# Kernel tuning notes

Hardware: AMD Instinct MI355X
Metric: run time of the kernel (lower is better)

Reference implementation:

```python
"""Hybrid streaming-encoder trunk: 2 interleaved layers with post-LN DeepNorm residuals and Hymba-style meta tokens.

Layer i uses token mixer (i mod 2): layer 0 is a multi-scale causal pooling mixer (PoolFormer style), layer 1 is
forgetting attention (FoX). Each token mixer is followed by a dense SwiGLU FFN. Every sub-layer is applied as
h <- LayerNorm(alpha * h + sublayer(h)).

Inputs:
  x           (BATCH, SEQ, D_MODEL)                    frame features
  meta_tokens (N_META, D_MODEL)                        learned prefix tokens
  pool_w      (N_POOL_LAYERS, N_POOL_GROUPS, C, C)     per-group linear maps, C = D_MODEL / 4
  pool_scale  (N_POOL_LAYERS, D_MODEL)                 per-channel scale
  fox_w_in    (N_FOX_LAYERS, D_MODEL, 3*D_MODEL + N_HEADS)  single combined q/k/v/forget projection
  fox_b_f     (N_FOX_LAYERS, N_HEADS)                  forget-gate bias
  fox_w_o     (N_FOX_LAYERS, D_MODEL, D_MODEL)         attention output projection
  ffn_w_gate, ffn_w_up (DEPTH, D_MODEL, D_FF); ffn_w_down (DEPTH, D_FF, D_MODEL)
  ln_g, ln_b  (DEPTH, 2, D_MODEL)                      post-norm gains / biases (after mixer, after FFN)
Output: (BATCH, SEQ, D_MODEL); the meta-token positions are dropped.
"""
import jax, jax.numpy as jnp
from jax import lax

D_MODEL = 1024
BATCH = 8
SEQ = 4096
DEPTH = 2

CHUNK = 64
Q_BLOCK = 2 * CHUNK
N_META = 16
N_MIXERS = 2
POOL_WINDOWS = (2, 4, 8, 16)
N_POOL_GROUPS = len(POOL_WINDOWS)
POOL_GROUP = D_MODEL // N_POOL_GROUPS
MAX_WINDOW = max(POOL_WINDOWS)
N_HEADS = 16
HEAD_DIM = D_MODEL // N_HEADS
D_FF = -(-8 * D_MODEL // (3 * 256)) * 256
N_POOL_LAYERS = (DEPTH + 1) // 2
N_FOX_LAYERS = DEPTH // 2
DN_ALPHA = (2.0 * DEPTH) ** 0.25
DN_BETA = (8.0 * DEPTH) ** -0.25
LN_EPS = 1e-5


def layer_norm(x, g, b):
    xf = x.astype(jnp.float32)
    mu = jnp.mean(xf, axis=-1, keepdims=True)
    var = jnp.mean(jnp.square(xf - mu), axis=-1, keepdims=True)
    y = (xf - mu) * lax.rsqrt(var + LN_EPS)
    return (y * g.astype(jnp.float32) + b.astype(jnp.float32)).astype(x.dtype)


def pool_mixer(x, w_grp, scale):
    """Multi-scale trailing-mean pooling minus identity, per-group linear map, per-channel scale.
    x (B, L, D); w_grp (G, C, C); scale (D,)."""
    B, L, D = x.shape
    xf = x.astype(jnp.float32)
    P = jnp.pad(jnp.cumsum(xf, axis=1), ((0, 0), (MAX_WINDOW, 0), (0, 0)))
    t1 = jnp.arange(1, L + 1, dtype=jnp.float32)
    groups = []
    for g, w in enumerate(POOL_WINDOWS):
        sl = slice(g * POOL_GROUP, (g + 1) * POOL_GROUP)
        win_sum = P[:, MAX_WINDOW:MAX_WINDOW + L, sl] - P[:, MAX_WINDOW - w:MAX_WINDOW - w + L, sl]
        cnt = jnp.minimum(t1, float(w))[None, :, None]
        groups.append(win_sum / cnt - xf[:, :, sl])
    y = jnp.stack(groups, axis=2).astype(x.dtype)
    y = jnp.einsum('blgc,gce->blge', y, w_grp).reshape(B, L, D)
    return y * scale


def fox_mixer(x, w_in, b_f, w_o):
    """Forgetting attention: softmax(q k^T / sqrt(d) + c_t - c_s) with c = cumsum(log sigmoid(w_f x + b_f)),
    strictly causal per frame, swept over 128-query blocks. x (B, L, D)."""
    B, L, D = x.shape
    proj = jnp.einsum('bld,de->ble', x, w_in)
    q, k, v, f_logit = jnp.split(proj, [D, 2 * D, 3 * D], axis=-1)
    to_heads = lambda t: t.reshape(B, L, N_HEADS, HEAD_DIM).transpose(0, 2, 1, 3)
    q, k, v = to_heads(q), to_heads(k), to_heads(v)
    log_f = jax.nn.log_sigmoid((f_logit + b_f).astype(jnp.float32))
    c = jnp.cumsum(log_f, axis=1).transpose(0, 2, 1)
    Lp = -(-L // Q_BLOCK) * Q_BLOCK
    pad = Lp - L
    padl = lambda t: jnp.pad(t, ((0, 0), (0, 0), (0, pad), (0, 0)))
    q, k, v = padl(q), padl(k), padl(v)
    c = jnp.pad(c, ((0, 0), (0, 0), (0, pad)))
    scale = HEAD_DIM ** -0.5
    neg = jnp.finfo(jnp.float32).min
    outs = []
    for qb in range(Lp // Q_BLOCK):
        q0, q1 = qb * Q_BLOCK, (qb + 1) * Q_BLOCK
        s = jnp.einsum('bhqd,bhkd->bhqk', q[:, :, q0:q1], k[:, :, :q1],
                       preferred_element_type=jnp.float32) * scale
        s = s + c[:, :, q0:q1, None] - c[:, :, None, :q1]
        mask = jnp.arange(q0, q1)[:, None] >= jnp.arange(q1)[None, :]
        s = jnp.where(mask[None, None], s, neg)
        p = jax.nn.softmax(s, axis=-1).astype(v.dtype)
        outs.append(jnp.einsum('bhqk,bhkd->bhqd', p, v[:, :, :q1]))
    o = jnp.concatenate(outs, axis=2)[:, :, :L]
    o = o.transpose(0, 2, 1, 3).reshape(B, L, D)
    return jnp.einsum('bld,de->ble', o, w_o)


def swiglu(x, w_gate, w_up, w_down):
    hg = jnp.einsum('bld,df->blf', x, w_gate)
    hu = jnp.einsum('bld,df->blf', x, w_up)
    return jnp.einsum('blf,fd->bld', jax.nn.silu(hg) * hu, w_down)


def setup_inputs(seed: int = 0) -> dict:
    key = jax.random.key(seed)
    ks = jax.random.split(key, 16)
    nrm = lambda k, shp: jax.random.normal(k, shp, dtype=jnp.float32)
    D, H, C, F = D_MODEL, N_HEADS, POOL_GROUP, D_FF
    x = nrm(ks[0], (BATCH, SEQ, D))
    meta_tokens = nrm(ks[1], (N_META, D))
    pool_w = nrm(ks[2], (N_POOL_LAYERS, N_POOL_GROUPS, C, C)) * (C ** -0.5) * DN_BETA
    pool_scale = 1.0 + 0.02 * nrm(ks[3], (N_POOL_LAYERS, D))
    w_qk = nrm(ks[4], (N_FOX_LAYERS, D, 2 * D)) * (D ** -0.5)
    w_v = nrm(ks[5], (N_FOX_LAYERS, D, D)) * (D ** -0.5) * DN_BETA
    w_f = nrm(ks[6], (N_FOX_LAYERS, D, H)) * (D ** -0.5)
    fox_w_in = jnp.concatenate([w_qk, w_v, w_f], axis=-1)
    fox_b_f = 2.0 + 0.1 * nrm(ks[7], (N_FOX_LAYERS, H))
    fox_w_o = nrm(ks[8], (N_FOX_LAYERS, D, D)) * (D ** -0.5) * DN_BETA
    ffn_w_gate = nrm(ks[9], (DEPTH, D, F)) * (D ** -0.5) * DN_BETA
    ffn_w_up = nrm(ks[10], (DEPTH, D, F)) * (D ** -0.5) * DN_BETA
    ffn_w_down = nrm(ks[11], (DEPTH, F, D)) * (F ** -0.5) * DN_BETA
    ln_g = 1.0 + 0.02 * nrm(ks[12], (DEPTH, 2, D))
    ln_b = 0.02 * nrm(ks[13], (DEPTH, 2, D))
    return {"x": x, "meta_tokens": meta_tokens, "pool_w": pool_w, "pool_scale": pool_scale,
            "fox_w_in": fox_w_in, "fox_b_f": fox_b_f, "fox_w_o": fox_w_o,
            "ffn_w_gate": ffn_w_gate, "ffn_w_up": ffn_w_up, "ffn_w_down": ffn_w_down,
            "ln_g": ln_g, "ln_b": ln_b}


def reference(x, meta_tokens, pool_w, pool_scale, fox_w_in, fox_b_f, fox_w_o,
              ffn_w_gate, ffn_w_up, ffn_w_down, ln_g, ln_b):
    B = x.shape[0]
    meta = jnp.broadcast_to(meta_tokens[None].astype(x.dtype), (B, N_META, D_MODEL))
    h = jnp.concatenate([meta, x], axis=1)
    for i in range(DEPTH):
        j = i // N_MIXERS
        if i % N_MIXERS == 0:
            m = pool_mixer(h, pool_w[j], pool_scale[j])
        else:
            m = fox_mixer(h, fox_w_in[j], fox_b_f[j], fox_w_o[j])
        h = layer_norm(DN_ALPHA * h + m, ln_g[i, 0], ln_b[i, 0])
        f = swiglu(h, ffn_w_gate[i], ffn_w_up[i], ffn_w_down[i])
        h = layer_norm(DN_ALPHA * h + f, ln_g[i, 1], ln_b[i, 1])
    return h[:, N_META:]
```

## Files before the change

kernel.hip:

```cpp
#include <hip/hip_runtime.h>
#include <hip/hip_cooperative_groups.h>
#include <cstdio>
#include <cstdint>
namespace cg = cooperative_groups;

#define LAS __attribute__((address_space(3)))
typedef unsigned short bf16_t;
typedef short bf16x8 __attribute__((ext_vector_type(8)));
typedef short s16x4 __attribute__((ext_vector_type(4)));
typedef float f32x4 __attribute__((ext_vector_type(4)));
typedef float f32x2 __attribute__((ext_vector_type(2)));
typedef float f32x16 __attribute__((ext_vector_type(16)));
typedef unsigned u32x4 __attribute__((ext_vector_type(4)));
typedef unsigned u32x2 __attribute__((ext_vector_type(2)));
typedef __bf16 bf16x2_t __attribute__((ext_vector_type(2)));

constexpr int BATCH = 8, SEQ = 4096, NMETA = 16, LSEQ = SEQ + NMETA;
constexpr int D = 1024, DFF = 2816, NH = 16, HD = 64;
constexpr int M = BATCH * LSEQ;
constexpr int MP = 33024;
constexpr int LPAD = 4352, PADF = 240;
constexpr int MA = BATCH * LPAD;
constexpr int NIN = 3328;
constexpr float ALPHA = 1.41421356237309515f;
constexpr float LN_EPS = 1e-5f;
constexpr float LOG2E = 1.4426950408889634f;
constexpr float QSCALE = 0.125f * LOG2E;
constexpr float NEGBIG = -1e30f;

constexpr size_t MiB = 1u << 20;
constexpr size_t WS_CTL = 0;
constexpr size_t WS_WPOOL = 1 * MiB, WS_WGU0 = 2 * MiB, WS_WD0 = 13 * MiB, WS_WIN = 19 * MiB, WS_WO = 26 * MiB, WS_WGU1 = 28 * MiB, WS_WD1 = 39 * MiB;
constexpr size_t WS_H = 45 * MiB;
constexpr size_t WS_HB = 174 * MiB;
constexpr size_t WS_O = WS_HB;
constexpr size_t WS_ACT = 242 * MiB;
constexpr size_t WS_Q = 242 * MiB, WS_K = 310 * MiB, WS_V = 378 * MiB;
constexpr size_t WS_LF = 446 * MiB;
constexpr size_t WS_C2 = 449 * MiB;
constexpr size_t WS_END = 452 * MiB;
static_assert(WS_WD1 + (size_t)D * DFF * 2 <= WS_H && WS_O + (size_t)MA * D * 2 <= WS_ACT && WS_H + (size_t)MP * D * 4 <= WS_HB && WS_HB + (size_t)MP * D * 2 <= WS_ACT && WS_ACT + (size_t)MP * DFF * 2 <= WS_LF, "ws map");
static_assert(WS_Q + (size_t)MA * D * 2 <= WS_K && WS_K + (size_t)MA * D * 2 <= WS_V && WS_V + (size_t)MA * D * 2 <= WS_LF, "ws map 2");
static_assert(WS_V - WS_K == WS_K - WS_Q && WS_LF + (size_t)M * 16 * 4 <= WS_C2 && WS_C2 + (size_t)128 * LPAD * 4 <= WS_END, "ws map 3");

constexpr int LDS_BYTES = 135168;
constexpr int LDSCTL_OFF = 131072;


__device__ __forceinline__ int lane_id_asm() { int l; asm volatile("v_mbcnt_lo_u32_b32 %0, -1, 0\n\tv_mbcnt_hi_u32_b32 %0, -1, %0" : "=v"(l)); return l; }
__device__ __forceinline__ void grid_bar(unsigned* ctr, unsigned target, int wave) {
    asm volatile("s_waitcnt vmcnt(0)" ::: "memory");
    __syncthreads();
    if (wave == 0 && lane_id_asm() == 0) {
        __builtin_amdgcn_fence(__ATOMIC_RELEASE, "agent");
        asm volatile("s_waitcnt vmcnt(0)" ::: "memory");
        __hip_atomic_fetch_add(ctr, 1u, __ATOMIC_RELAXED, __HIP_MEMORY_SCOPE_AGENT);
        while (__hip_atomic_load(ctr, __ATOMIC_RELAXED, __HIP_MEMORY_SCOPE_AGENT) < target) __builtin_amdgcn_s_sleep(2);
        __builtin_amdgcn_fence(__ATOMIC_ACQUIRE, "agent");
        asm volatile("s_waitcnt vmcnt(0)" ::: "memory");
    }
    __syncthreads();
}

namespace pg8 {
constexpr int BM = 256, BK = 64, HALF = 128, HTB = HALF * BK * 2, NXCD = 8, WGM = 8;
__host__ __device__ __forceinline__ int lds_byte(int r, int c) { const int st = (r >> 4) * 2 + (c >> 5), rr = r & 15, cc = c & 31, ob = rr * 64 + cc * 2; return st * 1024 + (ob ^ (((ob >> 9) & 1) << 5)); }
__host__ __device__ __forceinline__ void stage_rc(int b, int& R, int& C) { const int st = b / 1024, sb = b % 1024, swz = sb ^ (((sb >> 9) & 1) << 5); R = (st >> 1) * 16 + swz / 64; C = (st & 1) * 32 + (swz % 64) / 2; }
__host__ __device__ __forceinline__ int perm32(int rho) { const int n = rho >> 4, i = rho & 15; return 8 * (i >> 2) + 4 * n + (i & 3); }

struct Unit { int pm, pn; };
struct Gemm { const bf16_t* A; const bf16_t* Bt; int lda, ldb, K, a_pn_bytes; };

struct StaticOrder {
    int nM, nN, nwg, G, c;
    __device__ void init(int M_, int N_, int G_, int c_) { nM = M_ / BM; nN = N_ / BM; nwg = nM * nN; G = G_; c = c_; }
    __device__ bool next(int i, Unit& u) const {
        const long L = (long)i * G + c; if (L >= nwg) return false;
        int wgid = (int)L; { const int q = nwg / NXCD, r = nwg % NXCD, xcd = wgid % NXCD, off = wgid / NXCD; wgid = (xcd < r ? xcd * (q + 1) : r * (q + 1) + (xcd - r) * q) + off; }
        const int nig = WGM * nN, gid = wgid / nig, fm = gid * WGM, gsz = (nM - fm) < WGM ? (nM - fm) : WGM;
        u.pm = fm + ((wgid % nig) % gsz); u.pn = (wgid % nig) / gsz; return true;
    }
};

template <class Epi, class Sched, bool ALIGN_EPI>
__device__ __forceinline__ void gemm_phase(LAS unsigned char* lds, const Gemm g, const Sched& S, const Epi& E, const int wid) {
    const int lane = lane_id_asm(), tid = wid * 64 + lane;
    const int wr = wid >> 2, wc = wid & 3, fr = lane & 15, fq = lane >> 4;
    const int nt = g.K / BK;
    unsigned voffA[2], voffB[2];
#pragma unroll
    for (int i = 0; i < 2; ++i) { int R, C; stage_rc(tid * 16 + i * 8192, R, C); const int Rb = (R & ~31) + perm32(R & 31);
        voffA[i] = (unsigned)(R * g.lda + C) * 2u; voffB[i] = (unsigned)(Rb * g.ldb + C) * 2u; }
    const size_t kstep = (size_t)(BK * 2);
    const size_t hA = (size_t)HALF * g.lda * 2, hB = (size_t)HALF * g.ldb * 2, tA = 2 * hA, tB = 2 * hB;
    const unsigned ldsw = (unsigned)wid * 1024u;
    const int aoff = lds_byte(wr * 64 + fr, fq * 8), boff = lds_byte(wc * 32 + fr, fq * 8);
#define PG8_SA(b, h) (((b) * 2 + (h)) * HTB)
#define PG8_SB(b, h) ((4 + (b) * 2 + (h)) * HTB)
#define PG8_STAGE(bufoff, gbase, voff) do { _Pragma("unroll") for (int _i = 0; _i < 2; ++_i) \
        __builtin_amdgcn_global_load_lds((const unsigned*)((const char*)(gbase) + (voff)[_i]), (LAS unsigned*)(lds + (bufoff) + ldsw + _i * 8192), 16, 0, 0); } while (0)
#define PG8_LDA(dst, b, h) do { _Pragma("unroll") for (int m = 0; m < 4; ++m) _Pragma("unroll") for (int k = 0; k < 2; ++k) dst[m][k] = *(const LAS bf16x8*)(lds + PG8_SA(b, h) + aoff + m * 2048 + k * 1024); } while (0)
#define PG8_LDB(dst, b, h) do { _Pragma("unroll") for (int n = 0; n < 2; ++n) _Pragma("unroll") for (int k = 0; k < 2; ++k) dst[n][k] = *(const LAS bf16x8*)(lds + PG8_SB(b, h) + boff + n * 2048 + k * 1024); } while (0)
#define PG8_MMA(ai, bj, At, Bt) do { __builtin_amdgcn_s_setprio(1); _Pragma("unroll") for (int m = 0; m < 4; ++m) _Pragma("unroll") for (int n = 0; n < 2; ++n) _Pragma("unroll") for (int k = 0; k < 2; ++k) \
        acc[ai][bj][m][n] = __builtin_amdgcn_mfma_f32_16x16x32_bf16(Bt[n][k], At[m][k], acc[ai][bj][m][n], 0, 0, 0); __builtin_amdgcn_s_setprio(0); } while (0)
#define PG8_WAIT_V(n) asm volatile("s_waitcnt vmcnt(" #n ")" ::: "memory")
#define PG8_WAIT_L(n) asm volatile("s_waitcnt lgkmcnt(" #n ")" ::: "memory")
#define PG8_BAR __builtin_amdgcn_s_barrier()
#define PG8_SCHED __builtin_amdgcn_sched_barrier(0)
    Unit cur, nxt; int ui = 0;
    if (!S.next(0, cur)) return;
    f32x4 acc[2][2][4][2];
#pragma unroll
    for (int a = 0; a < 2; ++a)
#pragma unroll
        for (int b = 0; b < 2; ++b)
#pragma unroll
            for (int m = 0; m < 4; ++m)
#pragma unroll
                for (int n = 0; n < 2; ++n) acc[a][b][m][n] = (f32x4){0.f, 0.f, 0.f, 0.f};
    bf16x8 At[4][2], B0[2][2], B1[2][2];
    const char* cA = (const char*)g.A + (size_t)cur.pm * tA + (size_t)cur.pn * g.a_pn_bytes; const char* cB = (const char*)g.Bt + (size_t)cur.pn * tB;
    PG8_STAGE(PG8_SB(0, 0), cB, voffB); PG8_STAGE(PG8_SB(0, 1), cB + hB, voffB); PG8_STAGE(PG8_SA(0, 0), cA, voffA); PG8_STAGE(PG8_SA(0, 1), cA + hA, voffA);
    if (wr == 1) PG8_BAR;
    PG8_WAIT_V(2); PG8_BAR;
    PG8_STAGE(PG8_SB(1, 0), cB + kstep, voffB); PG8_STAGE(PG8_SA(1, 0), cA + kstep, voffA); PG8_STAGE(PG8_SB(1, 1), cB + hB + kstep, voffB);
    PG8_WAIT_V(6); PG8_BAR;
    for (;;) {
        const bool has_next = S.next(ui + 1, nxt);
        const char* nA = has_next ? (const char*)g.A + (size_t)nxt.pm * tA + (size_t)nxt.pn * g.a_pn_bytes : cA; const char* nB = has_next ? (const char*)g.Bt + (size_t)nxt.pn * tB : cB;
        for (int t = 0; t < nt; t += 2) {
            const bool last = (t == nt - 2);
            const char* a1 = cA + (size_t)(t + 1) * kstep;
            const char* a2 = last ? nA : cA + (size_t)(t + 2) * kstep; const char* b2 = last ? nB : cB + (size_t)(t + 2) * kstep;
            const char* a3 = a2 + kstep; const char* b3 = b2 + kstep;
            PG8_LDB(B0, 0, 0); PG8_LDB(B1, 0, 1); PG8_SCHED; PG8_LDA(At, 0, 0); PG8_STAGE(PG8_SA(1, 1), a1 + hA, voffA);
            PG8_WAIT_V(8); PG8_WAIT_L(0); PG8_BAR; PG8_MMA(0, 0, At, B0); PG8_MMA(0, 1, At, B1); PG8_BAR; PG8_SCHED;
            PG8_LDA(At, 0, 1); PG8_STAGE(PG8_SB(0, 0), b2, voffB); PG8_STAGE(PG8_SB(0, 1), b2 + hB, voffB); PG8_STAGE(PG8_SA(0, 0), a2, voffA);
            PG8_WAIT_V(8); PG8_WAIT_L(0); PG8_BAR; PG8_MMA(1, 0, At, B0); PG8_MMA(1, 1, At, B1); PG8_BAR; PG8_SCHED;
            PG8_LDB(B0, 1, 0); PG8_LDB(B1, 1, 1); PG8_SCHED; PG8_LDA(At, 1, 0); PG8_STAGE(PG8_SA(0, 1), a2 + hA, voffA);
            PG8_WAIT_V(8); PG8_WAIT_L(0); PG8_BAR; PG8_MMA(0, 0, At, B0); PG8_MMA(0, 1, At, B1); PG8_BAR; PG8_SCHED;
            PG8_LDA(At, 1, 1); PG8_STAGE(PG8_SB(1, 0), b3, voffB); PG8_STAGE(PG8_SB(1, 1), b3 + hB, voffB); PG8_STAGE(PG8_SA(1, 0), a3, voffA);
            PG8_WAIT_V(8); PG8_WAIT_L(0); PG8_BAR; PG8_MMA(1, 0, At, B0); PG8_MMA(1, 1, At, B1); PG8_BAR; PG8_SCHED;
        }
        if constexpr (ALIGN_EPI) { if (wr == 0) PG8_BAR; }
        E(acc, cur, wr, wc, fr, fq);
        if (!has_next) break;
#pragma unroll
        for (int a = 0; a < 2; ++a)
#pragma unroll
            for (int b = 0; b < 2; ++b)
#pragma unroll
                for (int m = 0; m < 4; ++m)
#pragma unroll
                    for (int n = 0; n < 2; ++n) acc[a][b][m][n] = (f32x4){0.f, 0.f, 0.f, 0.f};
        cur = nxt; cA = nA; cB = nB; ++ui;
        if constexpr (ALIGN_EPI) { if (wr == 1) PG8_BAR; }
    }
    PG8_WAIT_V(0);
    if constexpr (!ALIGN_EPI) { if (wr == 0) PG8_BAR; }
    PG8_BAR;
#undef PG8_SA
#undef PG8_SB
#undef PG8_STAGE
#undef PG8_LDA
#undef PG8_LDB
#undef PG8_MMA
#undef PG8_WAIT_V
#undef PG8_WAIT_L
#undef PG8_BAR
#undef PG8_SCHED
}

__device__ __forceinline__ unsigned cvt_pk_bf16(float lo, float hi) { f32x2 v = {lo, hi}; bf16x2_t b = __builtin_convertvector(v, bf16x2_t); return __builtin_bit_cast(unsigned, b); }
__device__ __forceinline__ float silu_f(float x) { return x * __builtin_amdgcn_rcpf(1.0f + __builtin_amdgcn_exp2f(-LOG2E * x)); }

struct EpiSwiGLU {
    bf16_t* O;
    __device__ __forceinline__ void operator()(const f32x4 (&acc)[2][2][4][2], const Unit& u, int wr, int wc, int fr, int fq) const {
        const int row0 = u.pm * BM + wr * 64 + fr, col0 = u.pn * 128 + wc * 32 + 8 * fq;
#pragma unroll
        for (int ai = 0; ai < 2; ++ai)
#pragma unroll
            for (int m = 0; m < 4; ++m) {
                bf16_t* rowp = O + (size_t)(row0 + ai * HALF + m * 16) * DFF + col0;
                const f32x4 g0 = acc[ai][0][m][0], g1 = acc[ai][0][m][1], u0 = acc[ai][1][m][0], u1 = acc[ai][1][m][1];
                u32x4 w;
                w.x = cvt_pk_bf16(silu_f(g0[0]) * u0[0], silu_f(g0[1]) * u0[1]); w.y = cvt_pk_bf16(silu_f(g0[2]) * u0[2], silu_f(g0[3]) * u0[3]);
                w.z = cvt_pk_bf16(silu_f(g1[0]) * u1[0], silu_f(g1[1]) * u1[1]); w.w = cvt_pk_bf16(silu_f(g1[2]) * u1[2], silu_f(g1[3]) * u1[3]);
                *(u32x4*)rowp = w;
                asm volatile("" ::: "memory");
            }
    }
};
struct EpiResid {
    float* H;
    __device__ __forceinline__ void operator()(const f32x4 (&acc)[2][2][4][2], const Unit& u, int wr, int wc, int fr, int fq) const {
        const int row0 = u.pm * BM + wr * 64 + fr, col0 = u.pn * BM + wc * 32 + 8 * fq;
#pragma unroll
        for (int ai = 0; ai < 2; ++ai)
#pragma unroll
            for (int m = 0; m < 4; ++m) {
                const int row = row0 + ai * HALF + m * 16;
                if (row < M) {
                    float* rowp = H + (size_t)row * D + col0;
#pragma unroll
                    for (int bj = 0; bj < 2; ++bj)
#pragma unroll
                        for (int n = 0; n < 2; ++n) { f32x4* p = (f32x4*)(rowp + bj * HALF + 4 * n); const f32x4 v = *p; *p = v * ALPHA + acc[ai][bj][m][n]; }
                }
            }
    }
};
struct EpiOutProj {
    float* H;
    __device__ __forceinline__ void operator()(const f32x4 (&acc)[2][2][4][2], const Unit& u, int wr, int wc, int fr, int fq) const {
        const int b = u.pm / 17; const int minrow = (u.pm - b * 17 == 0) ? PADF : 0;
        const int lrow0 = wr * 64 + fr, col0 = u.pn * BM + wc * 32 + 8 * fq;
        float* base = H + ((size_t)(u.pm * BM) - (size_t)(PADF * (b + 1))) * D + col0;
#pragma unroll
        for (int ai = 0; ai < 2; ++ai)
#pragma unroll
            for (int m = 0; m < 4; ++m) {
                const int lrow = lrow0 + ai * HALF + m * 16;
                if (lrow >= minrow) {
                    float* rowp = base + (size_t)lrow * D;
#pragma unroll
                    for (int bj = 0; bj < 2; ++bj)
#pragma unroll
                        for (int n = 0; n < 2; ++n) { f32x4* p = (f32x4*)(rowp + bj * HALF + 4 * n); const f32x4 v = *p; *p = v * ALPHA + acc[ai][bj][m][n]; }
                }
                asm volatile("" ::: "memory");
            }
    }
};
struct EpiPool {
    const float* x; const float* meta; const float* scale; float* H;
    __device__ __forceinline__ void operator()(const f32x4 (&acc)[2][2][4][2], const Unit& u, int wr, int wc, int fr, int fq) const {
        const int row0 = u.pm * BM + wr * 64 + fr, col0 = u.pn * BM + wc * 32 + 8 * fq;
        const int blo = (u.pm * BM) / LSEQ, bound = (blo + 1) * LSEQ;
#pragma unroll
        for (int ai = 0; ai < 2; ++ai)
#pragma unroll
            for (int m = 0; m < 4; ++m) {
                const int row = row0 + ai * HALF + m * 16;
                if (row < M) {
                    const int b = blo + (row >= bound ? 1 : 0), p = row - b * LSEQ;
                    const float* src = (p < NMETA ? meta + (size_t)p * D : x + (size_t)(row - NMETA * (b + 1)) * D) + col0;
                    float* rowp = H + (size_t)row * D + col0;
#pragma unroll
                    for (int bj = 0; bj < 2; ++bj)
#pragma unroll
                        for (int n = 0; n < 2; ++n) { const f32x4 v = *(const f32x4*)(src + bj * HALF + 4 * n); const f32x4 sc = *(const f32x4*)(scale + col0 + bj * HALF + 4 * n);
                            *(f32x4*)(rowp + bj * HALF + 4 * n) = v * ALPHA + acc[ai][bj][m][n] * sc; }
                }
                asm volatile("" ::: "memory");
            }
    }
};
struct EpiQKV {
    bf16_t* QKV; float* LF;
    __device__ __forceinline__ void operator()(const f32x4 (&acc)[2][2][4][2], const Unit& u, int wr, int wc, int fr, int fq) const {
        const int row0 = u.pm * BM + wr * 64 + fr; const int t = u.pn >> 2;
        const int blo = (u.pm * BM) / LSEQ, bound = (blo + 1) * LSEQ;
        if (t < 3) {
            bf16_t* base = QKV + (size_t)t * ((WS_K - WS_Q) / 2); const float sc = (t == 0) ? QSCALE : 1.0f;
            const int col0 = (u.pn & 3) * BM + wc * 32 + 8 * fq;
#pragma unroll
            for (int ai = 0; ai < 2; ++ai)
#pragma unroll
                for (int m = 0; m < 4; ++m) {
                    const int row = row0 + ai * HALF + m * 16;
                    if (row < M) {
                        const int prow = row + PADF * (blo + 1) + (row >= bound ? PADF : 0);
                        bf16_t* rowp = base + (size_t)prow * D + col0;
#pragma unroll
                        for (int bj = 0; bj < 2; ++bj) { const f32x4 v0 = acc[ai][bj][m][0] * sc, v1 = acc[ai][bj][m][1] * sc;
                            u32x4 w; w.x = cvt_pk_bf16(v0[0], v0[1]); w.y = cvt_pk_bf16(v0[2], v0[3]); w.z = cvt_pk_bf16(v1[0], v1[1]); w.w = cvt_pk_bf16(v1[2], v1[3]);
                            *(u32x4*)(rowp + bj * HALF) = w; }
                    }
                    asm volatile("" ::: "memory");
                }
        } else if (wc == 0 && fq < 2) {
#pragma unroll
            for (int ai = 0; ai < 2; ++ai)
#pragma unroll
                for (int m = 0; m < 4; ++m) {
                    const int row = row0 + ai * HALF + m * 16;
                    if (row < M) {
#pragma unroll
                        for (int n = 0; n < 2; ++n) *(f32x4*)(LF + (size_t)row * 16 + 8 * fq + 4 * n) = acc[ai][0][m][n];
                    }
                }
        }
    }
};
}

__device__ __forceinline__ float wave_sum(float v) {
#pragma unroll
    for (int o = 1; o < 64; o <<= 1) v += __shfl_xor(v, o);
    return v;
}
__device__ __forceinline__ unsigned pk2(float lo, float hi) { return pg8::cvt_pk_bf16(lo, hi); }

__device__ __forceinline__ void transpose_item(const float* W, int ldw, int k0, int n0, int n_valid, bf16_t* WT, int ldwt, int dst_row0, LAS float* scr, int lane) {
#pragma unroll 8
    for (int i = 0; i < 32; ++i) { const int kk = 2 * i + (lane >> 5); const int n = n0 + (lane & 31); scr[kk * 33 + (lane & 31)] = (n < n_valid) ? W[(size_t)(k0 + kk) * ldw + n] : 0.f; }
    asm volatile("s_waitcnt lgkmcnt(0)" ::: "memory");
    const int c = lane & 7;
#pragma unroll
    for (int j = 0; j < 4; ++j) { const int n = (lane >> 3) + 8 * j; const LAS float* s = scr + (8 * c) * 33 + n;
        u32x4 o; o.x = pk2(s[0 * 33], s[1 * 33]); o.y = pk2(s[2 * 33], s[3 * 33]); o.z = pk2(s[4 * 33], s[5 * 33]); o.w = pk2(s[6 * 33], s[7 * 33]);
        *(u32x4*)(WT + (size_t)(dst_row0 + n) * ldwt + k0 + 8 * c) = o; }
    asm volatile("s_waitcnt lgkmcnt(0)" ::: "memory");
}

struct Args {
    const float* x; const float* meta; const float* pool_w; const float* pool_scale; const float* w_in; const float* b_f; const float* w_o;
    const float* w_gate; const float* w_up; const float* w_down; const float* ln_g; const float* ln_b;
    float* out; unsigned char* ws;
};

__device__ __forceinline__ void phase_prologue(const Args& a, LAS unsigned char* lds, int gw, int NGW, int wave, int lane) {
    unsigned char* ws = a.ws;
    LAS float* scr = (LAS float*)(lds + wave * 16384);
    constexpr int I_POOL = 4 * 4 * 8;
    constexpr int I_GU = 16 * 88;
    constexpr int I_DN = 44 * 32;
    constexpr int I_IN = 16 * 104;
    constexpr int I_O = 16 * 32;
    constexpr int NITEMS = I_POOL + 4 * I_GU + 2 * I_DN + I_IN + I_O;
    for (int it = gw; it < NITEMS; it += NGW) {
        int r = it;
        if (r < I_POOL) { const int g = r / 32, rr = r % 32, kb = rr / 8, nb = rr % 8;
            transpose_item(a.pool_w + (size_t)g * 65536, 256, 64 * kb, 32 * nb, 256, (bf16_t*)(ws + WS_WPOOL), 256, g * 256 + 32 * nb, scr, lane); continue; }
        r -= I_POOL;
        if (r < 4 * I_GU) { const int which = r / I_GU, rr = r % I_GU, layer = which >> 1, up = which & 1, kb = rr / 88, nb = rr % 88, n0 = 32 * nb;
            const float* W = (up ? a.w_up : a.w_gate) + (size_t)layer * D * DFF;
            bf16_t* WT = (bf16_t*)(ws + (layer ? WS_WGU1 : WS_WGU0));
            transpose_item(W, DFF, 64 * kb, n0, DFF, WT, D, (n0 / 128) * 256 + up * 128 + (n0 % 128), scr, lane); continue; }
        r -= 4 * I_GU;
        if (r < 2 * I_DN) { const int layer = r / I_DN, rr = r % I_DN, kb = rr / 32, nb = rr % 32;
            transpose_item(a.w_down + (size_t)layer * DFF * D, D, 64 * kb, 32 * nb, D, (bf16_t*)(ws + (layer ? WS_WD1 : WS_WD0)), DFF, 32 * nb, scr, lane); continue; }
        r -= 2 * I_DN;
        if (r < I_IN) { const int kb = r / 104, nb = r % 104;
            transpose_item(a.w_in, 3 * D + NH, 64 * kb, 32 * nb, 3 * D + NH, (bf16_t*)(ws + WS_WIN), D, 32 * nb, scr, lane); continue; }
        r -= I_IN;
        { const int kb = r / 32, nb = r % 32; transpose_item(a.w_o, D, 64 * kb, 32 * nb, D, (bf16_t*)(ws + WS_WO), D, 32 * nb, scr, lane); }
    }
    bf16_t* Y = (bf16_t*)(ws + WS_ACT);
    constexpr int CH_PER_B = LSEQ / 16;
    for (int ck = gw; ck < BATCH * CH_PER_B; ck += NGW) {
        const int b = ck / CH_PER_B, r0 = (ck % CH_PER_B) * 16;
        f32x4 S[4];
#pragma unroll
        for (int g = 0; g < 4; ++g) S[g] = (f32x4){0.f, 0.f, 0.f, 0.f};
#define H0ROW(p) (((p) < NMETA) ? a.meta + (size_t)(p) * D : a.x + ((size_t)b * SEQ + ((p) - NMETA)) * D)
#pragma unroll
        for (int g = 0; g < 4; ++g) { const int w = 2 << g;
            for (int s = r0 - w + 1; s < r0; ++s) if (s >= 0) S[g] += *(const f32x4*)(H0ROW(s) + g * 256 + lane * 4); }
        for (int p = r0; p < r0 + 16; ++p) {
            const float* cur = H0ROW(p);
#pragma unroll
            for (int g = 0; g < 4; ++g) { const int w = 2 << g;
                const f32x4 xv = *(const f32x4*)(cur + g * 256 + lane * 4);
                S[g] += xv;
                const int cnt = (p + 1 < w) ? (p + 1) : w;
                const f32x4 y = S[g] * (1.0f / (float)cnt) - xv;
                u32x2 o; o.x = pk2(y[0], y[1]); o.y = pk2(y[2], y[3]);
                *(u32x2*)(Y + (size_t)(b * LSEQ + p) * D + g * 256 + lane * 4) = o;
                const int sub = p - w + 1;
                if (sub >= 0) S[g] -= *(const f32x4*)(H0ROW(sub) + g * 256 + lane * 4);
            }
        }
#undef H0ROW
    }
}

template <bool FINAL>
__device__ __forceinline__ void phase_ln(const Args& a, const float* g, const float* bta, int gw, int NGW, int lane) {
    float* H = (float*)(a.ws + WS_H); bf16_t* HB = (bf16_t*)(a.ws + WS_HB);
    f32x4 gv[4], bv[4];
#pragma unroll
    for (int j = 0; j < 4; ++j) { gv[j] = *((const f32x4*)g + lane + 64 * j); bv[j] = *((const f32x4*)bta + lane + 64 * j); }
    for (int m = gw; m < M; m += NGW) {
        f32x4* xr = (f32x4*)(H + (size_t)m * D) + lane;
        f32x4 v[4]; float s = 0.f;
#pragma unroll
        for (int j = 0; j < 4; ++j) { v[j] = xr[64 * j]; s += (v[j].x + v[j].y) + (v[j].z + v[j].w); }
        const float mean = wave_sum(s) * (1.f / D); float s2 = 0.f;
#pragma unroll
        for (int j = 0; j < 4; ++j) { v[j] = v[j] - mean; s2 += (v[j].x * v[j].x + v[j].y * v[j].y) + (v[j].z * v[j].z + v[j].w * v[j].w); }
        const float rstd = 1.f / sqrtf(wave_sum(s2) * (1.f / D) + LN_EPS);
        if (FINAL) {
            const int b = m / LSEQ, p = m - b * LSEQ;
            if (p >= NMETA) { f32x4* o = (f32x4*)(a.out + ((size_t)b * SEQ + (p - NMETA)) * D) + lane;
#pragma unroll
                for (int j = 0; j < 4; ++j) o[64 * j] = v[j] * rstd * gv[j] + bv[j]; }
        } else {
            u32x2* o8 = (u32x2*)(HB + (size_t)m * D) + lane;
#pragma unroll
            for (int j = 0; j < 4; ++j) { const f32x4 y = v[j] * rstd * gv[j] + bv[j]; xr[64 * j] = y; u32x2 w; w.x = pk2(y.x, y.y); w.y = pk2(y.z, y.w); o8[64 * j] = w; }
        }
    }
}

__device__ __forceinline__ float log2_sigmoid(float xx) { return -LOG2E * (fmaxf(-xx, 0.f) + log1pf(__expf(-fabsf(xx)))); }
__device__ __forceinline__ void phase_cumsum(const Args& a, int gw, int NGW, int lane) {
    const float* LF = (const float*)(a.ws + WS_LF); float* C2 = (float*)(a.ws + WS_C2);
    for (int bh = gw; bh < BATCH * NH; bh += NGW) {
        const int b = bh >> 4, h = bh & 15;
        const float bias = a.b_f[h];
        const int p0 = lane * 65; const int p1 = (p0 + 65 < LSEQ) ? p0 + 65 : LSEQ;
        float sum = 0.f;
        for (int p = p0; p < p1; ++p) sum += log2_sigmoid(LF[(size_t)(b * LSEQ + p) * 16 + h] + bias);
        float incl = sum;
#pragma unroll
        for (int off = 1; off < 64; off <<= 1) { const float t = __shfl_up(incl, off); if (lane >= off) incl += t; }
        float run = incl - sum;
        for (int p = p0; p < p1; ++p) { run += log2_sigmoid(LF[(size_t)(b * LSEQ + p) * 16 + h] + bias); C2[(size_t)bh * LPAD + PADF + p] = run; }
        for (int i = lane; i < PADF; i += 64) C2[(size_t)bh * LPAD + i] = 0.f;
    }
    { unsigned* KMAX = (unsigned*)(a.ws + WS_CTL) + 256; const bf16_t* Kb = (const bf16_t*)(a.ws + WS_K);
      for (int it = gw; it < BATCH * NH * 65; it += NGW) {
          const int bh = it / 65, t = 3 + it % 65, b = bh >> 4, h = bh & 15; const int pp = t * 64 + lane;
          float n2 = 0.f;
          if (pp >= PADF) { const u32x4* kp = (const u32x4*)(Kb + ((size_t)b * LPAD + pp) * D + h * HD);
#pragma unroll
              for (int c = 0; c < 8; ++c) { const u32x4 w = kp[c];
#pragma unroll
                  for (int j = 0; j < 4; ++j) { const float lo = __uint_as_float(w[j] << 16), hi = __uint_as_float(w[j] & 0xffff0000u); n2 += lo * lo + hi * hi; } } }
#pragma unroll
          for (int o = 1; o < 64; o <<= 1) n2 = fmaxf(n2, __shfl_xor(n2, o));
          if (lane == 0) atomicMax(KMAX + bh, __float_as_uint(sqrtf(n2)));
      } }
    for (int r = gw; r < 3 * BATCH * PADF; r += NGW) {
        const int t = r / (BATCH * PADF), rr = r % (BATCH * PADF), b = rr / PADF, pp = rr % PADF;
        bf16_t* base = (bf16_t*)(a.ws + (t == 0 ? WS_Q : t == 1 ? WS_K : WS_V)) + (size_t)(b * LPAD + pp) * D;
        u32x4 z = {0u, 0u, 0u, 0u};
        *((u32x4*)base + lane) = z; *((u32x4*)base + 64 + lane) = z;
    }
}

namespace att {
constexpr int RSK = 144, RSV = 192, KBUF = 64 * RSK, VBUF = 64 * RSV;
constexpr int OFF_K = 0, OFF_V = 2 * KBUF, OFF_C = OFF_V + 2 * VBUF, OFF_W = OFF_C + 2 * 256, TOTAL = OFF_W + 8 * 256;
static_assert(TOTAL <= 131072, "attention LDS");
constexpr int NQB = LPAD / 256;
constexpr int NUNITS = BATCH * NH * NQB;
__device__ __forceinline__ int crow(int r, int hi) { return (r & 3) + 8 * (r >> 2) + 4 * hi; }

__device__ __forceinline__ void attn_unit(int bh, int qb, const bf16_t* Q, const bf16_t* K, const bf16_t* V, bf16_t* O, const float* C2, const unsigned* KMAXp, LAS unsigned char* lds, const int wid) {
    const int lane = lane_id_asm(), tid = wid * 64 + lane, r32 = lane & 31, hi = lane >> 5;
    const int b = bh >> 4, h = bh & 15;
    const size_t rowbase = (size_t)b * LPAD;
    const int qw0 = qb * 256 + wid * 32, myq = qw0 + r32;
    bf16x8 qr[4];
    { const bf16_t* Qp = Q + (rowbase + myq) * D + h * HD;
#pragma unroll
      for (int d0 = 0; d0 < 4; ++d0) qr[d0] = *(const bf16x8*)(Qp + d0 * 16 + hi * 8); }
    const float cq = C2[(size_t)bh * LPAD + myq];
    float m_run = NEGBIG, l_run = 0.f;
    f32x16 o[2];
#pragma unroll
    for (int r = 0; r < 16; ++r) { o[0][r] = 0.f; o[1][r] = 0.f; }
    const int thi = 4 * qb + 3;
    int t_lo;
    { float qn2 = 0.f;
#pragma unroll
      for (int d0 = 0; d0 < 4; ++d0)
#pragma unroll
          for (int j = 0; j < 8; ++j) { const float v = __uint_as_float(((unsigned)(unsigned short)qr[d0][j]) << 16); qn2 += v * v; }
// ... 51 lines not shown
                for (int j = 0; j < 4; ++j) { p0[4 * g + j] += cq - c0[j]; p1[4 * g + j] += cq - c1[j]; }
            }
            if (t == 3 || k0 + 63 > qw0) {
#pragma unroll
                for (int r = 0; r < 16; ++r) { const int kv = k0 + crow(r, hi);
                    if (kv > myq || kv < PADF) p0[r] = NEGBIG;
                    if (kv + 32 > myq || kv + 32 < PADF) p1[r] = NEGBIG; }
            }
            float mx = fmaxf(p0[0], p1[0]);
#pragma unroll
            for (int r = 1; r < 16; ++r) mx = fmaxf(mx, fmaxf(p0[r], p1[r]));
            mx = fmaxf(mx, __shfl_xor(mx, 32));
            const float m_new = fmaxf(m_run, mx);
            if (__any(m_new > m_run)) {
                const float alpha = __builtin_amdgcn_exp2f(m_run - m_new);
                l_run *= alpha;
                if (hi == 0) wsf[r32] = alpha;
                asm volatile("s_waitcnt lgkmcnt(0)" ::: "memory");
#pragma unroll
                for (int g = 0; g < 4; ++g) { const f32x4 f = *(const LAS f32x4*)(wsf + 8 * g + 4 * hi);
#pragma unroll
                    for (int j = 0; j < 4; ++j) { o[0][4 * g + j] *= f[j]; o[1][4 * g + j] *= f[j]; } }
                asm volatile("s_waitcnt lgkmcnt(0)" ::: "memory");
                m_run = m_new;
            }
            float ls = 0.f;
#pragma unroll
            for (int r = 0; r < 16; ++r) { p0[r] = __builtin_amdgcn_exp2f(p0[r] - m_run); p1[r] = __builtin_amdgcn_exp2f(p1[r] - m_run); ls += p0[r] + p1[r]; }
            l_run += ls;
            bf16x8 pa[4];
#pragma unroll
            for (int s = 0; s < 4; ++s) { u32x4 w;
#pragma unroll
                for (int j = 0; j < 4; ++j) { const int r = 8 * (s & 1) + 2 * j; w[j] = (s < 2) ? pg8::cvt_pk_bf16(p0[r], p0[r + 1]) : pg8::cvt_pk_bf16(p1[r], p1[r + 1]); }
                pa[s] = __builtin_bit_cast(bf16x8, w); }
#pragma unroll
            for (int d0 = 0; d0 < 2; ++d0)
#pragma unroll
                for (int s = 0; s < 4; ++s) {
                    const LAS unsigned char* vp = Vb + vtr_off + (16 * s) * RSV + d0 * 64;
                    const s16x4 lo = __builtin_bit_cast(s16x4, __builtin_amdgcn_ds_read_tr16_b64_v4i16((LAS s16x4*)vp));
                    const s16x4 hh = __builtin_bit_cast(s16x4, __builtin_amdgcn_ds_read_tr16_b64_v4i16((LAS s16x4*)(vp + 8 * RSV)));
                    const bf16x8 vb = __builtin_shufflevector(lo, hh, 0, 1, 2, 3, 4, 5, 6, 7);
                    o[d0] = __builtin_amdgcn_mfma_f32_32x32x16_bf16(pa[s], vb, o[d0], 0, 0, 0);
                }
        }
        if (t > t_lo) {
            const int nb = buf ^ 1;
            *(LAS u32x4*)(lds + OFF_K + nb * KBUF + srow * RSK + sch * 16) = kvn; *(LAS u32x4*)(lds + OFF_V + nb * VBUF + srow * RSV + sch * 16) = vvn;
            if (tid < 64) *(LAS float*)(lds + OFF_C + nb * 256 + tid * 4) = cn;
        }
        __syncthreads();
    }
    float l_tot = l_run + __shfl_xor(l_run, 32);
    if (hi == 0) wsf[r32] = 1.0f / l_tot;
    asm volatile("s_waitcnt lgkmcnt(0)" ::: "memory");
    bf16_t* Op = O + (rowbase + qw0) * D + h * HD + r32;
#pragma unroll
    for (int g = 0; g < 4; ++g) { const f32x4 f = *(const LAS f32x4*)(wsf + 8 * g + 4 * hi);
#pragma unroll
        for (int j = 0; j < 4; ++j) { const int r = 4 * g + j; const int qrow = crow(r, hi);
            const unsigned w0 = pg8::cvt_pk_bf16(o[0][r] * f[j], 0.f), w1 = pg8::cvt_pk_bf16(o[1][r] * f[j], 0.f);
            Op[(size_t)qrow * D] = (bf16_t)(w0 & 0xffffu); Op[(size_t)qrow * D + 32] = (bf16_t)(w1 & 0xffffu); } }
    asm volatile("s_waitcnt lgkmcnt(0)" ::: "memory");
    __syncthreads();
}
}

__global__ void __launch_bounds__(512, 2) fwd_megakernel(Args a) {
    extern __shared__ __attribute__((aligned(16))) unsigned char lds_raw[];
    LAS unsigned char* lds = (LAS unsigned char*)lds_raw;
    const int wave = __builtin_amdgcn_readfirstlane(threadIdx.x >> 6);
    const int G = gridDim.x, bx = blockIdx.x;
    const int vcu = (G % 8 == 0) ? (bx % 8) * (G / 8) + bx / 8 : bx;
    const int gw = vcu * 8 + wave, NGW = G * 8;
    unsigned char* ws = a.ws;
    float* H = (float*)(ws + WS_H); bf16_t* HB = (bf16_t*)(ws + WS_HB); bf16_t* ACT = (bf16_t*)(ws + WS_ACT);
    unsigned* barctr = (unsigned*)(ws + WS_CTL) + 64; unsigned nbar = 0;
#define LANE() lane_id_asm()
#define GSYNC() do { ++nbar; grid_bar(barctr, nbar * (unsigned)G, wave); } while (0)

    phase_prologue(a, lds, gw, NGW, wave, LANE());
    cg::this_grid().sync();
    { pg8::Gemm g{ACT, (const bf16_t*)(ws + WS_WPOOL), D, 256, 256, 512}; pg8::StaticOrder S; S.init(MP, D, G, bx);
      pg8::EpiPool E{a.x, a.meta, a.pool_scale, H};
      pg8::gemm_phase<pg8::EpiPool, pg8::StaticOrder, true>(lds, g, S, E, wave); }
    GSYNC();
    phase_ln<false>(a, a.ln_g, a.ln_b, gw, NGW, LANE());
    GSYNC();
#define FFN_PHASES(layer) do { \
        { pg8::Gemm g{HB, (const bf16_t*)(ws + ((layer) ? WS_WGU1 : WS_WGU0)), D, D, D, 0}; pg8::StaticOrder S; S.init(MP, 2 * DFF, G, bx); \
          pg8::EpiSwiGLU E{ACT}; \
          pg8::gemm_phase<pg8::EpiSwiGLU, pg8::StaticOrder, true>(lds, g, S, E, wave); } \
        GSYNC(); \
        { pg8::Gemm g{ACT, (const bf16_t*)(ws + ((layer) ? WS_WD1 : WS_WD0)), DFF, DFF, DFF, 0}; pg8::StaticOrder S; S.init(MP, D, G, bx); \
          pg8::EpiResid E{H}; \
          pg8::gemm_phase<pg8::EpiResid, pg8::StaticOrder, true>(lds, g, S, E, wave); } \
        GSYNC(); } while (0)
    FFN_PHASES(0);
    phase_ln<false>(a, a.ln_g + D, a.ln_b + D, gw, NGW, LANE());
    GSYNC();
    { pg8::Gemm g{HB, (const bf16_t*)(ws + WS_WIN), D, D, D, 0}; pg8::StaticOrder S; S.init(MP, NIN, G, bx);
      pg8::EpiQKV E{(bf16_t*)(ws + WS_Q), (float*)(ws + WS_LF)};
      pg8::gemm_phase<pg8::EpiQKV, pg8::StaticOrder, true>(lds, g, S, E, wave); }
    GSYNC();
    phase_cumsum(a, gw, NGW, LANE());
    GSYNC();
#ifndef REP_ATT
#define REP_ATT 1
#endif
    for (int rep = 0; rep < REP_ATT; ++rep) { unsigned* ctr = (unsigned*)(ws + WS_CTL) + 128 * rep; LAS unsigned* sh = (LAS unsigned*)(lds + LDSCTL_OFF);
      for (;;) {
          if (wave == 0 && LANE() == 0) sh[0] = atomicAdd(ctr, 1u);
          __syncthreads();
          const unsigned idx = sh[0];
          __syncthreads();
          if (idx >= (unsigned)att::NUNITS) break;
          const int qb = att::NQB - 1 - (int)(idx / (BATCH * NH)), bh = (int)(idx % (BATCH * NH));
          att::attn_unit(bh, qb, (const bf16_t*)(ws + WS_Q), (const bf16_t*)(ws + WS_K), (const bf16_t*)(ws + WS_V), (bf16_t*)(ws + WS_O), (const float*)(ws + WS_C2), (const unsigned*)(ws + WS_CTL) + 256, lds, wave);
      } }
    GSYNC();
    { pg8::Gemm g{(const bf16_t*)(ws + WS_O), (const bf16_t*)(ws + WS_WO), D, D, D, 0}; pg8::StaticOrder S; S.init(MA, D, G, bx);
      pg8::EpiOutProj E{H};
      pg8::gemm_phase<pg8::EpiOutProj, pg8::StaticOrder, true>(lds, g, S, E, wave); }
    GSYNC();
    phase_ln<false>(a, a.ln_g + 2 * D, a.ln_b + 2 * D, gw, NGW, LANE());
    GSYNC();
    FFN_PHASES(1);
    phase_ln<true>(a, a.ln_g + 3 * D, a.ln_b + 3 * D, gw, NGW, LANE());
}

extern "C" void kernel_launch(void* const* d_in, const int* in_sizes, int n_in, void* d_out, int out_size, void* d_ws, size_t ws_size, hipStream_t stream) {
    static int grid = 0;
    if (grid == 0) {
        if (n_in != 12 || ws_size < WS_END) { fprintf(stderr, "kernel_launch: unexpected n_in %d / ws_size %zu\n", n_in, ws_size); grid = -1; return; }
        int dev = 0, cus = 0, per_cu = 0;
        hipGetDevice(&dev);
        hipDeviceGetAttribute(&cus, hipDeviceAttributeMultiprocessorCount, dev);
        hipFuncSetAttribute((const void*)fwd_megakernel, hipFuncAttributeMaxDynamicSharedMemorySize, LDS_BYTES);
        hipOccupancyMaxActiveBlocksPerMultiprocessor(&per_cu, (const void*)fwd_megakernel, 512, LDS_BYTES);
        if (per_cu < 1) { fprintf(stderr, "kernel_launch: occupancy query says %d blocks per CU\n", per_cu); grid = -1; return; }
        grid = cus;
    }
    if (grid < 0) return;
    hipMemsetAsync((char*)d_ws + WS_CTL, 0, 4096, stream);
    Args a{};
    a.x = (const float*)d_in[0]; a.meta = (const float*)d_in[1]; a.pool_w = (const float*)d_in[2]; a.pool_scale = (const float*)d_in[3];
    a.w_in = (const float*)d_in[4]; a.b_f = (const float*)d_in[5]; a.w_o = (const float*)d_in[6];
    a.w_gate = (const float*)d_in[7]; a.w_up = (const float*)d_in[8]; a.w_down = (const float*)d_in[9]; a.ln_g = (const float*)d_in[10]; a.ln_b = (const float*)d_in[11];
    a.out = (float*)d_out; a.ws = (unsigned char*)d_ws;
    void* args[] = {&a};
    hipError_t e = hipLaunchCooperativeKernel((const void*)fwd_megakernel, dim3(grid), dim3(512), args, LDS_BYTES, stream);
    if (e != hipSuccess) fprintf(stderr, "cooperative launch failed: %s (grid %d)\n", hipGetErrorString(e), grid);
}
```

Before: 2.529 ms.

## Split-K the GEMM tail tile and skip meta and pad rows in late GEMMs

The 128-row remainder tile of the layer-0 down projection now runs as a separate split-K pass. Eleven K-chunk partials go to a new workspace buffer and are summed inside the following LayerNorm, so the main down-projection covers exactly 32768 rows, a whole number of tiles. The attention out-projection and the layer-1 FFN GEMMs use base/skip row addressing so they only touch the non-meta, non-pad rows that reach the output. This removes wasted tile work and a tail wave, at the cost of extra partial-sum traffic in the LayerNorm and more complex indexing. A leftover attention repetition loop is also dropped.

```diff
diff --git a/kernel.hip b/kernel.hip
--- a/kernel.hip
+++ b/kernel.hip
@@ -38,7 +38,8 @@
 constexpr size_t WS_Q = 242 * MiB, WS_K = 310 * MiB, WS_V = 378 * MiB;
 constexpr size_t WS_LF = 446 * MiB;
 constexpr size_t WS_C2 = 449 * MiB;
-constexpr size_t WS_END = 452 * MiB;
+constexpr size_t WS_P = 452 * MiB;
+constexpr size_t WS_END = 458 * MiB;
 static_assert(WS_WD1 + (size_t)D * DFF * 2 <= WS_H && WS_O + (size_t)MA * D * 2 <= WS_ACT && WS_H + (size_t)MP * D * 4 <= WS_HB && WS_HB + (size_t)MP * D * 2 <= WS_ACT && WS_ACT + (size_t)MP * DFF * 2 <= WS_LF, "ws map");
 static_assert(WS_Q + (size_t)MA * D * 2 <= WS_K && WS_K + (size_t)MA * D * 2 <= WS_V && WS_V + (size_t)MA * D * 2 <= WS_LF, "ws map 2");
 static_assert(WS_V - WS_K == WS_K - WS_Q && WS_LF + (size_t)M * 16 * 4 <= WS_C2 && WS_C2 + (size_t)128 * LPAD * 4 <= WS_END, "ws map 3");
@@ -68,8 +69,8 @@
 __host__ __device__ __forceinline__ void stage_rc(int b, int& R, int& C) { const int st = b / 1024, sb = b % 1024, swz = sb ^ (((sb >> 9) & 1) << 5); R = (st >> 1) * 16 + swz / 64; C = (st & 1) * 32 + (swz % 64) / 2; }
 __host__ __device__ __forceinline__ int perm32(int rho) { const int n = rho >> 4, i = rho & 15; return 8 * (i >> 2) + 4 * n + (i & 3); }
 
-struct Unit { int pm, pn; };
-struct Gemm { const bf16_t* A; const bf16_t* Bt; int lda, ldb, K, a_pn_bytes; };
+struct Unit { int pm, pn, koff; };
+struct Gemm { const bf16_t* A; const bf16_t* Bt; int lda, ldb, K, a_pn_bytes, a_base, a_skip; };
 
 struct StaticOrder {
     int nM, nN, nwg, G, c;
@@ -78,10 +79,14 @@
         const long L = (long)i * G + c; if (L >= nwg) return false;
         int wgid = (int)L; { const int q = nwg / NXCD, r = nwg % NXCD, xcd = wgid % NXCD, off = wgid / NXCD; wgid = (xcd < r ? xcd * (q + 1) : r * (q + 1) + (xcd - r) * q) + off; }
         const int nig = WGM * nN, gid = wgid / nig, fm = gid * WGM, gsz = (nM - fm) < WGM ? (nM - fm) : WGM;
-        u.pm = fm + ((wgid % nig) % gsz); u.pn = (wgid % nig) / gsz; return true;
-    }
-};
-
+        u.pm = fm + ((wgid % nig) % gsz); u.pn = (wgid % nig) / gsz; u.koff = 0; return true;
+    }
+};
+
+struct TailKOrder {
+    int pm_tail, nk, kchunk, c;
+    __device__ bool next(int i, Unit& u) const { if (i > 0 || c >= 4 * nk) return false; u.pm = pm_tail; u.pn = c & 3; u.koff = (c >> 2) * kchunk * 2; return true; }
+};
 template <class Epi, class Sched, bool ALIGN_EPI>
 __device__ __forceinline__ void gemm_phase(LAS unsigned char* lds, const Gemm g, const Sched& S, const Epi& E, const int wid) {
     const int lane = lane_id_asm(), tid = wid * 64 + lane;
@@ -92,7 +97,7 @@
     for (int i = 0; i < 2; ++i) { int R, C; stage_rc(tid * 16 + i * 8192, R, C); const int Rb = (R & ~31) + perm32(R & 31);
         voffA[i] = (unsigned)(R * g.lda + C) * 2u; voffB[i] = (unsigned)(Rb * g.ldb + C) * 2u; }
     const size_t kstep = (size_t)(BK * 2);
-    const size_t hA = (size_t)HALF * g.lda * 2, hB = (size_t)HALF * g.ldb * 2, tA = 2 * hA, tB = 2 * hB;
+    const size_t hA = (size_t)HALF * g.lda * 2, hB = (size_t)HALF * g.ldb * 2, tB = 2 * hB;
     const unsigned ldsw = (unsigned)wid * 1024u;
     const int aoff = lds_byte(wr * 64 + fr, fq * 8), boff = lds_byte(wc * 32 + fr, fq * 8);
 #define PG8_SA(b, h) (((b) * 2 + (h)) * HTB)
@@ -119,7 +124,8 @@
 #pragma unroll
                 for (int n = 0; n < 2; ++n) acc[a][b][m][n] = (f32x4){0.f, 0.f, 0.f, 0.f};
     bf16x8 At[4][2], B0[2][2], B1[2][2];
-    const char* cA = (const char*)g.A + (size_t)cur.pm * tA + (size_t)cur.pn * g.a_pn_bytes; const char* cB = (const char*)g.Bt + (size_t)cur.pn * tB;
+#define PG8_AROW(u_) ((size_t)((u_).pm * BM + g.a_base + ((u_).pm >> 4) * g.a_skip) * (size_t)(g.lda * 2) + (size_t)(u_).pn * g.a_pn_bytes + (size_t)(u_).koff)
+    const char* cA = (const char*)g.A + PG8_AROW(cur); const char* cB = (const char*)g.Bt + (size_t)cur.pn * tB + (size_t)cur.koff;
     PG8_STAGE(PG8_SB(0, 0), cB, voffB); PG8_STAGE(PG8_SB(0, 1), cB + hB, voffB); PG8_STAGE(PG8_SA(0, 0), cA, voffA); PG8_STAGE(PG8_SA(0, 1), cA + hA, voffA);
     if (wr == 1) PG8_BAR;
     PG8_WAIT_V(2); PG8_BAR;
@@ -127,7 +133,7 @@
     PG8_WAIT_V(6); PG8_BAR;
     for (;;) {
         const bool has_next = S.next(ui + 1, nxt);
-        const char* nA = has_next ? (const char*)g.A + (size_t)nxt.pm * tA + (size_t)nxt.pn * g.a_pn_bytes : cA; const char* nB = has_next ? (const char*)g.Bt + (size_t)nxt.pn * tB : cB;
+        const char* nA = has_next ? (const char*)g.A + PG8_AROW(nxt) : cA; const char* nB = has_next ? (const char*)g.Bt + (size_t)nxt.pn * tB + (size_t)nxt.koff : cB;
         for (int t = 0; t < nt; t += 2) {
             const bool last = (t == nt - 2);
             const char* a1 = cA + (size_t)(t + 1) * kstep;
@@ -159,6 +165,7 @@
     PG8_WAIT_V(0);
     if constexpr (!ALIGN_EPI) { if (wr == 0) PG8_BAR; }
     PG8_BAR;
+#undef PG8_AROW
 #undef PG8_SA
 #undef PG8_SB
 #undef PG8_STAGE
@@ -193,9 +200,9 @@
     }
 };
 struct EpiResid {
-    float* H;
+    float* H; int r_base, r_skip;
     __device__ __forceinline__ void operator()(const f32x4 (&acc)[2][2][4][2], const Unit& u, int wr, int wc, int fr, int fq) const {
-        const int row0 = u.pm * BM + wr * 64 + fr, col0 = u.pn * BM + wc * 32 + 8 * fq;
+        const int row0 = u.pm * BM + r_base + (u.pm >> 4) * r_skip + wr * 64 + fr, col0 = u.pn * BM + wc * 32 + 8 * fq;
 #pragma unroll
         for (int ai = 0; ai < 2; ++ai)
 #pragma unroll
@@ -211,26 +218,17 @@
             }
     }
 };
-struct EpiOutProj {
-    float* H;
+struct EpiPartial {
+    float* P; int kchunk2;
     __device__ __forceinline__ void operator()(const f32x4 (&acc)[2][2][4][2], const Unit& u, int wr, int wc, int fr, int fq) const {
-        const int b = u.pm / 17; const int minrow = (u.pm - b * 17 == 0) ? PADF : 0;
-        const int lrow0 = wr * 64 + fr, col0 = u.pn * BM + wc * 32 + 8 * fq;
-        float* base = H + ((size_t)(u.pm * BM) - (size_t)(PADF * (b + 1))) * D + col0;
-#pragma unroll
-        for (int ai = 0; ai < 2; ++ai)
-#pragma unroll
-            for (int m = 0; m < 4; ++m) {
-                const int lrow = lrow0 + ai * HALF + m * 16;
-                if (lrow >= minrow) {
-                    float* rowp = base + (size_t)lrow * D;
-#pragma unroll
-                    for (int bj = 0; bj < 2; ++bj)
-#pragma unroll
-                        for (int n = 0; n < 2; ++n) { f32x4* p = (f32x4*)(rowp + bj * HALF + 4 * n); const f32x4 v = *p; *p = v * ALPHA + acc[ai][bj][m][n]; }
-                }
-                asm volatile("" ::: "memory");
-            }
+        const int kc = u.koff / kchunk2; const int col0 = u.pn * BM + wc * 32 + 8 * fq;
+        float* base = P + ((size_t)kc * HALF + wr * 64 + fr) * D + col0;
+#pragma unroll
+        for (int m = 0; m < 4; ++m)
+#pragma unroll
+            for (int bj = 0; bj < 2; ++bj)
+#pragma unroll
+                for (int n = 0; n < 2; ++n) *(f32x4*)(base + (size_t)(m * 16) * D + bj * HALF + 4 * n) = acc[0][bj][m][n];
     }
 };
 struct EpiPool {
@@ -377,7 +375,7 @@
     }
 }
 
-template <bool FINAL>
+template <bool FINAL, bool TAILP>
 __device__ __forceinline__ void phase_ln(const Args& a, const float* g, const float* bta, int gw, int NGW, int lane) {
     float* H = (float*)(a.ws + WS_H); bf16_t* HB = (bf16_t*)(a.ws + WS_HB);
     f32x4 gv[4], bv[4];
@@ -387,7 +385,16 @@
         f32x4* xr = (f32x4*)(H + (size_t)m * D) + lane;
         f32x4 v[4]; float s = 0.f;
 #pragma unroll
-        for (int j = 0; j < 4; ++j) { v[j] = xr[64 * j]; s += (v[j].x + v[j].y) + (v[j].z + v[j].w); }
+        for (int j = 0; j < 4; ++j) v[j] = xr[64 * j];
+        if (TAILP && m >= 32768) {
+            const f32x4* pp = (const f32x4*)((const float*)(a.ws + WS_P) + (size_t)(m - 32768) * D) + lane;
+#pragma unroll
+            for (int j = 0; j < 4; ++j) { f32x4 t = v[j] * ALPHA;
+                for (int kc = 0; kc < 11; ++kc) t += pp[(size_t)kc * (128 * D / 4) + 64 * j];
+                v[j] = t; }
+        }
+#pragma unroll
+        for (int j = 0; j < 4; ++j) s += (v[j].x + v[j].y) + (v[j].z + v[j].w);
         const float mean = wave_sum(s) * (1.f / D); float s2 = 0.f;
 #pragma unroll
         for (int j = 0; j < 4; ++j) { v[j] = v[j] - mean; s2 += (v[j].x * v[j].x + v[j].y * v[j].y) + (v[j].z * v[j].z + v[j].w * v[j].w); }
@@ -605,34 +612,32 @@
 
     phase_prologue(a, lds, gw, NGW, wave, LANE());
     cg::this_grid().sync();
-    { pg8::Gemm g{ACT, (const bf16_t*)(ws + WS_WPOOL), D, 256, 256, 512}; pg8::StaticOrder S; S.init(MP, D, G, bx);
+    { pg8::Gemm g{ACT, (const bf16_t*)(ws + WS_WPOOL), D, 256, 256, 512, 0, 0}; pg8::StaticOrder S; S.init(MP, D, G, bx);
       pg8::EpiPool E{a.x, a.meta, a.pool_scale, H};
       pg8::gemm_phase<pg8::EpiPool, pg8::StaticOrder, true>(lds, g, S, E, wave); }
     GSYNC();
-    phase_ln<false>(a, a.ln_g, a.ln_b, gw, NGW, LANE());
-    GSYNC();
-#define FFN_PHASES(layer) do { \
-        { pg8::Gemm g{HB, (const bf16_t*)(ws + ((layer) ? WS_WGU1 : WS_WGU0)), D, D, D, 0}; pg8::StaticOrder S; S.init(MP, 2 * DFF, G, bx); \
-          pg8::EpiSwiGLU E{ACT}; \
-          pg8::gemm_phase<pg8::EpiSwiGLU, pg8::StaticOrder, true>(lds, g, S, E, wave); } \
-        GSYNC(); \
-        { pg8::Gemm g{ACT, (const bf16_t*)(ws + ((layer) ? WS_WD1 : WS_WD0)), DFF, DFF, DFF, 0}; pg8::StaticOrder S; S.init(MP, D, G, bx); \
-          pg8::EpiResid E{H}; \
-          pg8::gemm_phase<pg8::EpiResid, pg8::StaticOrder, true>(lds, g, S, E, wave); } \
-        GSYNC(); } while (0)
-    FFN_PHASES(0);
-    phase_ln<false>(a, a.ln_g + D, a.ln_b + D, gw, NGW, LANE());
-    GSYNC();
-    { pg8::Gemm g{HB, (const bf16_t*)(ws + WS_WIN), D, D, D, 0}; pg8::StaticOrder S; S.init(MP, NIN, G, bx);
+    phase_ln<false, false>(a, a.ln_g, a.ln_b, gw, NGW, LANE());
+    GSYNC();
+    { pg8::Gemm g{HB, (const bf16_t*)(ws + WS_WGU0), D, D, D, 0, 0, 0}; pg8::StaticOrder S; S.init(MP, 2 * DFF, G, bx);
+      pg8::EpiSwiGLU E{ACT};
+      pg8::gemm_phase<pg8::EpiSwiGLU, pg8::StaticOrder, true>(lds, g, S, E, wave); }
+    GSYNC();
+    { pg8::Gemm g{ACT, (const bf16_t*)(ws + WS_WD0), DFF, DFF, 256, 0, 0, 0}; pg8::TailKOrder S{128, 11, 256, bx};
+      pg8::EpiPartial E{(float*)(ws + WS_P), 512};
+      pg8::gemm_phase<pg8::EpiPartial, pg8::TailKOrder, true>(lds, g, S, E, wave); }
+    { pg8::Gemm g{ACT, (const bf16_t*)(ws + WS_WD0), DFF, DFF, DFF, 0, 0, 0}; pg8::StaticOrder S; S.init(32768, D, G, bx);
+      pg8::EpiResid E{H, 0, 0};
+      pg8::gemm_phase<pg8::EpiResid, pg8::StaticOrder, true>(lds, g, S, E, wave); }
+    GSYNC();
+    phase_ln<false, true>(a, a.ln_g + D, a.ln_b + D, gw, NGW, LANE());
+    GSYNC();
+    { pg8::Gemm g{HB, (const bf16_t*)(ws + WS_WIN), D, D, D, 0, 0, 0}; pg8::StaticOrder S; S.init(MP, NIN, G, bx);
       pg8::EpiQKV E{(bf16_t*)(ws + WS_Q), (float*)(ws + WS_LF)};
       pg8::gemm_phase<pg8::EpiQKV, pg8::StaticOrder, true>(lds, g, S, E, wave); }
     GSYNC();
     phase_cumsum(a, gw, NGW, LANE());
     GSYNC();
-#ifndef REP_ATT
-#define REP_ATT 1
-#endif
-    for (int rep = 0; rep < REP_ATT; ++rep) { unsigned* ctr = (unsigned*)(ws + WS_CTL) + 128 * rep; LAS unsigned* sh = (LAS unsigned*)(lds + LDSCTL_OFF);
+    { unsigned* ctr = (unsigned*)(ws + WS_CTL); LAS unsigned* sh = (LAS unsigned*)(lds + LDSCTL_OFF);
       for (;;) {
           if (wave == 0 && LANE() == 0) sh[0] = atomicAdd(ctr, 1u);
           __syncthreads();
@@ -643,14 +648,21 @@
           att::attn_unit(bh, qb, (const bf16_t*)(ws + WS_Q), (const bf16_t*)(ws + WS_K), (const bf16_t*)(ws + WS_V), (bf16_t*)(ws + WS_O), (const float*)(ws + WS_C2), (const unsigned*)(ws + WS_CTL) + 256, lds, wave);
       } }
     GSYNC();
-    { pg8::Gemm g{(const bf16_t*)(ws + WS_O), (const bf16_t*)(ws + WS_WO), D, D, D, 0}; pg8::StaticOrder S; S.init(MA, D, G, bx);
-      pg8::EpiOutProj E{H};
-      pg8::gemm_phase<pg8::EpiOutProj, pg8::StaticOrder, true>(lds, g, S, E, wave); }
-    GSYNC();
-    phase_ln<false>(a, a.ln_g + 2 * D, a.ln_b + 2 * D, gw, NGW, LANE());
-    GSYNC();
-    FFN_PHASES(1);
-    phase_ln<true>(a, a.ln_g + 3 * D, a.ln_b + 3 * D, gw, NGW, LANE());
+    { pg8::Gemm g{(const bf16_t*)(ws + WS_O), (const bf16_t*)(ws + WS_WO), D, D, D, 0, 256, 256}; pg8::StaticOrder S; S.init(32768, D, G, bx);
+      pg8::EpiResid E{H, NMETA, NMETA};
+      pg8::gemm_phase<pg8::EpiResid, pg8::StaticOrder, true>(lds, g, S, E, wave); }
+    GSYNC();
+    phase_ln<false, false>(a, a.ln_g + 2 * D, a.ln_b + 2 * D, gw, NGW, LANE());
+    GSYNC();
+    { pg8::Gemm g{HB, (const bf16_t*)(ws + WS_WGU1), D, D, D, 0, NMETA, NMETA}; pg8::StaticOrder S; S.init(32768, 2 * DFF, G, bx);
+      pg8::EpiSwiGLU E{ACT};
+      pg8::gemm_phase<pg8::EpiSwiGLU, pg8::StaticOrder, true>(lds, g, S, E, wave); }
+    GSYNC();
+    { pg8::Gemm g{ACT, (const bf16_t*)(ws + WS_WD1), DFF, DFF, DFF, 0, 0, 0}; pg8::StaticOrder S; S.init(32768, D, G, bx);
+      pg8::EpiResid E{H, NMETA, NMETA};
+      pg8::gemm_phase<pg8::EpiResid, pg8::StaticOrder, true>(lds, g, S, E, wave); }
+    GSYNC();
+    phase_ln<true, false>(a, a.ln_g + 3 * D, a.ln_b + 3 * D, gw, NGW, LANE());
 }
 
 extern "C" void kernel_launch(void* const* d_in, const int* in_sizes, int n_in, void* d_out, int out_size, void* d_ws, size_t ws_size, hipStream_t stream) {
```

Measured after the change: 2.344 ms. 7.3% less time.
